# Performance work log

Hardware: AMD Instinct MI355X
Metric: run time of the kernel (lower is better)

The kernel has to match this reference:

```python
import jax, jax.numpy as jnp
from jax import lax

D_MODEL = 2048
BATCH = 4
SEQ = 2048
DEPTH = 2
DEC_BATCH = 128
DEC_SEQ = 4
PAST_LEN = 16384

HGRN_WIDTH = D_MODEL // 2
HGRN_HEAD_DIM = 128
HGRN_HEADS = HGRN_WIDTH // HGRN_HEAD_DIM
HGRN_CHUNK = 64
POOL_WIDTH = D_MODEL - HGRN_WIDTH
POOL_WINDOWS = (2, 4, 8, 16)
POOL_GROUPS = len(POOL_WINDOWS)
POOL_GROUP_DIM = POOL_WIDTH // POOL_GROUPS
POOL_BUF = max(POOL_WINDOWS) - 1
IN_PROJ_WIDTH = 4 * HGRN_WIDTH + POOL_WIDTH
PEER_HEADS = 8
PEER_N_KEYS = 128
PEER_N_EXPERTS = PEER_N_KEYS ** 2
PEER_TOPK = 16
PEER_QUERY_DIM = 256
PEER_HALF = PEER_QUERY_DIM // 2
PEER_BLOCK = 128
N_MOD = 6
EPS = 1e-6


def rmsnorm(x, g):
    xf = x.astype(jnp.float32)
    y = xf * lax.rsqrt(jnp.mean(xf * xf, axis=-1, keepdims=True) + EPS)
    return (y * g.astype(jnp.float32)).astype(x.dtype)


def modulate(x, shift, scale):
    return x * (1 + scale[:, None]) + shift[:, None]


def hgrn2_chunked(q, k, v, log_f, s0, chunk):
    dt = v.dtype
    B, T, H, DK = q.shape
    DV = v.shape[-1]
    n = -(-T // chunk)
    pad = n * chunk - T

    def prep(a):
        a = jnp.pad(a.astype(jnp.float32), ((0, 0), (0, pad), (0, 0), (0, 0)))
        return a.reshape(B, n, chunk, H, a.shape[-1]).swapaxes(0, 1)

    mask = jnp.tril(jnp.ones((chunk, chunk), dtype=bool))[None, :, :, None, None]

    def step(S, inp):
        qc, kc, vc, gc = inp
        G = jnp.cumsum(gc, axis=1)
        o_inter = jnp.einsum('bthk,bhkv->bthv', qc * jnp.exp(G), S)
        diff = G[:, :, None] - G[:, None, :]
        decay = jnp.exp(jnp.where(mask, diff, -jnp.inf))
        A = jnp.einsum('bthk,bshk,btshk->bths', qc, kc, decay)
        o_intra = jnp.einsum('bths,bshv->bthv', A, vc)
        g_end = G[:, -1]
        k_dec = kc * jnp.exp(g_end[:, None] - G)
        S_new = jnp.exp(g_end)[..., None] * S + jnp.einsum('bshk,bshv->bhkv', k_dec, vc)
        return S_new, o_inter + o_intra

    S_fin, o = lax.scan(step, s0.astype(jnp.float32), (prep(q), prep(k), prep(v), prep(log_f)))
    o = o.swapaxes(0, 1).reshape(B, n * chunk, H, DV)[:, :T]
    return o.astype(dt), S_fin.astype(s0.dtype)


def multiscale_pool(v, buf, start_pos):
    B, T, W = v.shape
    full = jnp.concatenate([buf.astype(v.dtype), v], axis=1)
    cs = jnp.pad(jnp.cumsum(full.astype(jnp.float32), axis=1), ((0, 0), (1, 0), (0, 0)))
    pos = start_pos + jnp.arange(T, dtype=jnp.int32)
    vf = v.astype(jnp.float32)
    outs = []
    for gi, w in enumerate(POOL_WINDOWS):
        sl = slice(gi * POOL_GROUP_DIM, (gi + 1) * POOL_GROUP_DIM)
        hi = cs[:, POOL_BUF + 1:POOL_BUF + 1 + T, sl]
        lo = cs[:, POOL_BUF + 1 - w:POOL_BUF + 1 - w + T, sl]
        cnt = jnp.minimum(w, pos + 1).astype(jnp.float32)
        outs.append((hi - lo) / cnt[None, :, None] - vf[..., sl])
    pooled = jnp.stack(outs, axis=2)
    return pooled, full[:, -POOL_BUF:]


def peer_ffn(h, wq, keys, u_tab, v_tab):
    B, T, D = h.shape
    N = B * T
    xt = h.reshape(N, D)
    qry = (xt @ wq).reshape(N, PEER_HEADS, 2, PEER_HALF).astype(jnp.float32)
    qry = qry * lax.rsqrt(jnp.mean(qry * qry, axis=-1, keepdims=True) + EPS)
    scores = jnp.einsum('nhpd,hpkd->nhpk', qry, keys.astype(jnp.float32))
    s1, i1 = lax.top_k(scores[:, :, 0], PEER_TOPK)
    s2, i2 = lax.top_k(scores[:, :, 1], PEER_TOPK)
    cand = (s1[..., :, None] + s2[..., None, :]).reshape(N, PEER_HEADS, PEER_TOPK * PEER_TOPK)
    cidx = (i1[..., :, None] * PEER_N_KEYS + i2[..., None, :]).reshape(N, PEER_HEADS, PEER_TOPK * PEER_TOPK)
    top_s, top_pos = lax.top_k(cand, PEER_TOPK)
    eidx = jnp.take_along_axis(cidx, top_pos, axis=-1)
    gate = jax.nn.softmax(top_s, axis=-1).astype(h.dtype)
    nb = -(-N // PEER_BLOCK)
    pad = nb * PEER_BLOCK - N
    xb = jnp.pad(xt, ((0, pad), (0, 0))).reshape(nb, PEER_BLOCK, D)
    eb = jnp.pad(eidx, ((0, pad), (0, 0), (0, 0))).reshape(nb, PEER_BLOCK, PEER_HEADS, PEER_TOPK)
    gb = jnp.pad(gate, ((0, pad), (0, 0), (0, 0))).reshape(nb, PEER_BLOCK, PEER_HEADS, PEER_TOPK)

    def block(args):
        xs, es, gs = args
        u = u_tab[es]
        a = jax.nn.gelu(jnp.einsum('bd,bhkd->bhk', xs, u), approximate=False) * gs
        return jnp.einsum('bhk,bhkd->bd', a, v_tab[es])

    out = lax.map(block, (xb, eb, gb)).reshape(nb * PEER_BLOCK, D)[:N]
    return out.reshape(B, T, D)


def hybrid_layer(x, c, hgrn_state, pool_buf, start_pos, lb, w_ada, b_ada, norm1_g, norm2_g,
                 w_in, w_out, hgrn_norm_g, pool_w, pool_b, pool_scale,
                 peer_wq, peer_keys, peer_u, peer_v):
    B, T, D = x.shape
    mod = jax.nn.silu(c) @ w_ada + b_ada
    sh1, sc1, g1, sh2, sc2, g2 = jnp.split(mod, N_MOD, axis=-1)
    h = modulate(rmsnorm(x, norm1_g), sh1, sc1)
    z = h @ w_in
    zq, zf, zi, zg, zp = jnp.split(
        z, [HGRN_WIDTH, 2 * HGRN_WIDTH, 3 * HGRN_WIDTH, 4 * HGRN_WIDTH], axis=-1)

    def heads(a):
        return a.reshape(B, T, HGRN_HEADS, HGRN_HEAD_DIM)

    q = jax.nn.silu(heads(zq))
    zf32 = heads(zf).astype(jnp.float32)
    lbh = lb.reshape(HGRN_HEADS, HGRN_HEAD_DIM).astype(jnp.float32)
    log_f = jnp.logaddexp(jnp.log(lbh), jnp.log1p(-lbh) + jax.nn.log_sigmoid(zf32))
    k = (1 - lbh) * jax.nn.sigmoid(-zf32)
    o, new_state = hgrn2_chunked(q, k, heads(zi), log_f, hgrn_state, min(HGRN_CHUNK, T))
    o_a = (rmsnorm(o, hgrn_norm_g) * jax.nn.silu(heads(zg))).reshape(B, T, HGRN_WIDTH)

    pooled, new_buf = multiscale_pool(zp, pool_buf, start_pos)
    pooled = pooled.astype(x.dtype)
    o_b = (jnp.einsum('btgi,gio->btgo', pooled, pool_w)
           + pool_b.reshape(POOL_GROUPS, POOL_GROUP_DIM)) * pool_scale.reshape(POOL_GROUPS, POOL_GROUP_DIM)
    o_b = o_b.reshape(B, T, POOL_WIDTH)

    mix = jnp.concatenate([o_a, o_b], axis=-1) @ w_out
    x = x + g1[:, None] * mix

    h2 = modulate(rmsnorm(x, norm2_g), sh2, sc2)
    x = x + g2[:, None] * peer_ffn(h2, peer_wq, peer_keys, peer_u, peer_v)
    return x, new_state, new_buf


def setup_inputs(seed: int = 0) -> dict:
    key = jax.random.key(seed)
    ks = jax.random.split(key, 24)

    def nrm(k, shape, scale):
        return jax.random.normal(k, shape, jnp.float32) * scale

    D = D_MODEL
    return {
        "x_prompt": nrm(ks[0], (BATCH, SEQ, D), 1.0),
        "x_sample": nrm(ks[1], (DEC_BATCH, DEC_SEQ, D), 1.0),
        "c_prompt": nrm(ks[2], (BATCH, D), 1.0),
        "c_sample": nrm(ks[3], (DEC_BATCH, D), 1.0),
        "state_hgrn": nrm(ks[4], (DEPTH, DEC_BATCH, HGRN_HEADS, HGRN_HEAD_DIM, HGRN_HEAD_DIM), 0.2),
        "state_pool": nrm(ks[5], (DEPTH, DEC_BATCH, POOL_BUF, POOL_WIDTH), 1.0),
        "w_ada": nrm(ks[6], (DEPTH, D, N_MOD * D), 0.5 * D ** -0.5),
        "b_ada": nrm(ks[7], (DEPTH, N_MOD * D), 0.01),
        "norm1_g": 1.0 + nrm(ks[8], (DEPTH, D), 0.02),
        "norm2_g": 1.0 + nrm(ks[9], (DEPTH, D), 0.02),
        "w_in": nrm(ks[10], (DEPTH, D, IN_PROJ_WIDTH), D ** -0.5),
        "w_out": nrm(ks[11], (DEPTH, D, D), D ** -0.5),
        "lb_logits": nrm(ks[12], (DEPTH, HGRN_WIDTH), 1.0),
        "hgrn_norm_g": 1.0 + nrm(ks[13], (DEPTH, HGRN_HEAD_DIM), 0.02),
        "pool_w": nrm(ks[14], (DEPTH, POOL_GROUPS, POOL_GROUP_DIM, POOL_GROUP_DIM), POOL_GROUP_DIM ** -0.5),
        "pool_b": nrm(ks[15], (DEPTH, POOL_WIDTH), 0.01),
        "pool_scale": 1.0 + nrm(ks[16], (DEPTH, POOL_WIDTH), 0.02),
        "peer_wq": nrm(ks[17], (DEPTH, D, PEER_HEADS * PEER_QUERY_DIM), D ** -0.5),
        "peer_keys": nrm(ks[18], (DEPTH, PEER_HEADS, 2, PEER_N_KEYS, PEER_HALF), PEER_HALF ** -0.5),
        "peer_u": nrm(ks[19], (DEPTH, PEER_N_EXPERTS, D), D ** -0.5),
        "peer_v": nrm(ks[20], (DEPTH, PEER_N_EXPERTS, D), PEER_HEADS ** -0.5),
        "final_g": 1.0 + nrm(ks[21], (D,), 0.02),
        "w_ada_final": nrm(ks[22], (D, 2 * D), 0.5 * D ** -0.5),
        "b_ada_final": nrm(ks[23], (2 * D,), 0.01),
    }


def reference(x_prompt, x_sample, c_prompt, c_sample, state_hgrn, state_pool,
              w_ada, b_ada, norm1_g, norm2_g, w_in, w_out, lb_logits, hgrn_norm_g,
              pool_w, pool_b, pool_scale, peer_wq, peer_keys, peer_u, peer_v,
              final_g, w_ada_final, b_ada_final):
    lb_all = jnp.cumsum(jax.nn.softmax(lb_logits.astype(jnp.float32), axis=0), axis=0)
    lb_all = lb_all - lb_all[0:1]

    zero_state = jnp.zeros((BATCH, HGRN_HEADS, HGRN_HEAD_DIM, HGRN_HEAD_DIM), x_prompt.dtype)
    zero_buf = jnp.zeros((BATCH, POOL_BUF, POOL_WIDTH), x_prompt.dtype)

    xp, xs = x_prompt, x_sample
    sp_list, bp_list, ss_list, bs_list = [], [], [], []
    for l in range(DEPTH):
        w = (lb_all[l], w_ada[l], b_ada[l], norm1_g[l], norm2_g[l], w_in[l], w_out[l],
             hgrn_norm_g[l], pool_w[l], pool_b[l], pool_scale[l],
             peer_wq[l], peer_keys[l], peer_u[l], peer_v[l])
        xp, sp, bp = hybrid_layer(xp, c_prompt, zero_state, zero_buf, 0, *w)
        xs, ss, bs = hybrid_layer(xs, c_sample, state_hgrn[l], state_pool[l], PAST_LEN, *w)
        sp_list.append(sp)
        bp_list.append(bp)
        ss_list.append(ss)
        bs_list.append(bs)

    def final_norm(x, c):
        mod = jax.nn.silu(c) @ w_ada_final + b_ada_final
        sh, sc = jnp.split(mod, 2, axis=-1)
        return modulate(rmsnorm(x, final_g), sh, sc)

    y_prompt = final_norm(xp, c_prompt)
    y_sample = final_norm(xs, c_sample)
    return (y_prompt, y_sample, jnp.stack(sp_list), jnp.stack(bp_list), jnp.stack(ss_list), jnp.stack(bs_list))
```

## Files before the change

### kernel.hip

```cpp
#ifndef HIPEMU
#include <hip/hip_runtime.h>
#include <cstdio>
#endif
#include <stdint.h>

#ifndef CFG_PB
#define CFG_PB 4
#define CFG_SEQ 2048
#define CFG_DB 128
#endif

#ifdef HIPEMU
#define DEV inline
#define LAS
#define READLANE_I(v, l) emu_readlane((v), (l))
#define READLANE_F(v, l) emu_readlane_f((v), (l))
#define MFMA_BF16(a, b, c) emu_mfma_bf16_16x16x32((a), (b), (c))
#define MFMA_F32(a, b, c) emu_mfma_f32_16x16x4((a), (b), (c))
#define __expf expf
#define __logf logf
#else
#define DEV __device__ __forceinline__
#define LAS __attribute__((address_space(3)))
#define READLANE_I(v, l) __builtin_amdgcn_readlane((v), (l))
// ... 288 lines not shown
    const size_t kstep = (size_t)(BK * 2);
    const size_t hstep = (size_t)HALF * K * 2;
    const size_t tstep = 2 * hstep;
    const unsigned ldsw = (unsigned)wid * 1024u;
    const int aoff = lds_byte(wr * 64 + fr, fq * 8), boff = lds_byte(wc * 32 + fr, fq * 8);
#define PG8_SA(b, h) (((b) * 2 + (h)) * HTB)
#define PG8_SB(b, h) ((4 + (b) * 2 + (h)) * HTB)
#define PG8_STAGE(bufoff, gbase, voff) do { _Pragma("unroll") for (int _i = 0; _i < 2; ++_i) \
        __builtin_amdgcn_global_load_lds((const unsigned*)((const char*)(gbase) + (voff)[_i]), (LAS unsigned*)(lds + (bufoff) + ldsw + _i * 8192), 16, 0, 0); } while (0)
#define PG8_LDA(dst, b, h) do { _Pragma("unroll") for (int m = 0; m < 4; ++m) _Pragma("unroll") for (int k = 0; k < 2; ++k) dst[m][k] = *(const LAS bf16x8*)(lds + PG8_SA(b, h) + aoff + m * 2048 + k * 1024); } while (0)
#define PG8_LDB(dst, b, h) do { _Pragma("unroll") for (int n = 0; n < 2; ++n) _Pragma("unroll") for (int k = 0; k < 2; ++k) dst[n][k] = *(const LAS bf16x8*)(lds + PG8_SB(b, h) + boff + n * 2048 + k * 1024); } while (0)
#define PG8_MMA(ai, bj, At, Bt) do { __builtin_amdgcn_s_setprio(1); _Pragma("unroll") for (int m = 0; m < 4; ++m) _Pragma("unroll") for (int n = 0; n < 2; ++n) _Pragma("unroll") for (int k = 0; k < 2; ++k) \
        acc[ai][bj][m][n] = __builtin_amdgcn_mfma_f32_16x16x32_bf16(Bt[n][k], At[m][k], acc[ai][bj][m][n], 0, 0, 0); __builtin_amdgcn_s_setprio(0); } while (0)
#define PG8_WAIT_V(n) asm volatile("s_waitcnt vmcnt(" #n ")" ::: "memory")
#define PG8_WAIT_L(n) asm volatile("s_waitcnt lgkmcnt(" #n ")" ::: "memory")
#define PG8_BAR __builtin_amdgcn_s_barrier()
#define PG8_SCHED __builtin_amdgcn_sched_barrier(0)
    Unit cur, nxt; int ui = 0;
    if (!S.next(0, cur)) return;
    f32x4 acc[2][2][4][2];
#pragma unroll
    for (int a = 0; a < 2; ++a)
#pragma unroll
        for (int b = 0; b < 2; ++b)
#pragma unroll
            for (int m = 0; m < 4; ++m)
#pragma unroll
                for (int n = 0; n < 2; ++n) acc[a][b][m][n] = (f32x4){0.f, 0.f, 0.f, 0.f};
    bf16x8 At[4][2], B0[2][2], B1[2][2];
    const char* cA = (const char*)g.A + (size_t)cur.pm * tstep; const char* cB = (const char*)g.Bt + (size_t)cur.pn * tstep;
    S.a_ready(cur);
    PG8_STAGE(PG8_SB(0, 0), cB, voffB); PG8_STAGE(PG8_SA(0, 0), cA, voffA); PG8_STAGE(PG8_SB(0, 1), cB + hstep, voffB); PG8_STAGE(PG8_SA(0, 1), cA + hstep, voffA);
    if (wr == 1) PG8_BAR;
    PG8_WAIT_V(4); PG8_BAR;
    PG8_STAGE(PG8_SB(1, 0), cB + kstep, voffB); PG8_STAGE(PG8_SA(1, 0), cA + kstep, voffA); PG8_STAGE(PG8_SB(1, 1), cB + hstep + kstep, voffB);
    PG8_WAIT_V(6); PG8_BAR;
    for (;;) {
        const bool has_next = S.next(ui + 1, nxt);
        const char* nA = has_next ? (const char*)g.A + (size_t)nxt.pm * tstep : cA; const char* nB = has_next ? (const char*)g.Bt + (size_t)nxt.pn * tstep : cB;
        for (int t = 0; t < nt; t += 2) {
            const bool last = (t == nt - 2);
            const char* a1 = cA + (size_t)(t + 1) * kstep;
            const char* a2 = last ? nA : cA + (size_t)(t + 2) * kstep; const char* b2 = last ? nB : cB + (size_t)(t + 2) * kstep;
            const char* a3 = a2 + kstep; const char* b3 = b2 + kstep;
            if (last && has_next) S.a_ready(nxt);
            PG8_LDB(B0, 0, 0); PG8_SCHED; PG8_LDA(At, 0, 0); PG8_STAGE(PG8_SA(1, 1), a1 + hstep, voffA);
            PG8_WAIT_L(8); PG8_BAR; PG8_WAIT_L(0); PG8_MMA(0, 0, At, B0); PG8_BAR; PG8_SCHED;
            PG8_LDB(B1, 0, 1); PG8_STAGE(PG8_SB(0, 0), b2, voffB);
            PG8_BAR; PG8_WAIT_L(0); PG8_MMA(0, 1, At, B1); PG8_BAR;
            PG8_LDA(At, 0, 1); PG8_STAGE(PG8_SA(0, 0), a2, voffA);
            PG8_BAR; PG8_WAIT_L(0); PG8_MMA(1, 0, At, B0); PG8_BAR; PG8_SCHED;
            PG8_STAGE(PG8_SB(0, 1), b2 + hstep, voffB);
            PG8_WAIT_V(6); PG8_BAR; PG8_MMA(1, 1, At, B1); PG8_BAR;
            PG8_LDB(B0, 1, 0); PG8_SCHED; PG8_LDA(At, 1, 0); PG8_STAGE(PG8_SA(0, 1), a2 + hstep, voffA);
            PG8_WAIT_L(8); PG8_BAR; PG8_WAIT_L(0); PG8_MMA(0, 0, At, B0); PG8_BAR; PG8_SCHED;
            PG8_LDB(B1, 1, 1); PG8_STAGE(PG8_SB(1, 0), b3, voffB);
            PG8_BAR; PG8_WAIT_L(0); PG8_MMA(0, 1, At, B1); PG8_BAR;
            PG8_LDA(At, 1, 1); PG8_STAGE(PG8_SA(1, 0), a3, voffA);
            PG8_BAR; PG8_WAIT_L(0); PG8_MMA(1, 0, At, B0); PG8_BAR; PG8_SCHED;
            PG8_STAGE(PG8_SB(1, 1), b3 + hstep, voffB);
            PG8_WAIT_V(6); PG8_BAR; PG8_MMA(1, 1, At, B1); PG8_BAR;
        }
        { int tz = threadIdx.x; asm volatile("" : "+v"(tz)); const int wz = tz >> 6, lz = tz & 63;
          E(acc, cur, wz >> 2, wz & 3, lz & 15, lz >> 4); } S.done(cur);
        if (!has_next) break;
#pragma unroll
        for (int a = 0; a < 2; ++a)
#pragma unroll
            for (int b = 0; b < 2; ++b)
#pragma unroll
                for (int m = 0; m < 4; ++m)
#pragma unroll
                    for (int n = 0; n < 2; ++n) acc[a][b][m][n] = (f32x4){0.f, 0.f, 0.f, 0.f};
        cur = nxt; cA = nA; cB = nB; ++ui;
    }
    PG8_WAIT_V(0);
    if (wr == 0) PG8_BAR;
    PG8_BAR;
#undef PG8_SA
#undef PG8_SB
#undef PG8_STAGE
#undef PG8_LDA
#undef PG8_LDB
#undef PG8_MMA
#undef PG8_WAIT_V
#undef PG8_WAIT_L
#undef PG8_BAR
#undef PG8_SCHED
}
#endif
}

constexpr int MBIG = (NP / 256) * 256;
template <class F> DEV void small_gemm(const bf16_t* A, const bf16_t* Bt, int K, unsigned char* lds, const F& f) {
    const int tid = threadIdx.x, lane = tid & 63, w = tid >> 6, g = lane >> 4, c16 = lane & 15;
    const int tiles_m = (NTOK - MBIG + 63) / 64, ntiles = tiles_m * 32, kw = K / 8;
    float* part = (float*)lds;
    for (int tl = blockIdx.x; tl < ntiles; tl += gridDim.x) {
        const int r0 = MBIG + (tl / 32) * 64, n0 = (tl % 32) * 64;
        f32x4 acc[4][4];
#pragma unroll
        for (int i = 0; i < 4; ++i)
#pragma unroll
            for (int j = 0; j < 4; ++j) acc[i][j] = (f32x4){0.f, 0.f, 0.f, 0.f};
        for (int k0 = w * kw; k0 < (w + 1) * kw; k0 += 128) {
            bf16x8 af[4][4], bfr[4][4];
#pragma unroll
            for (int u = 0; u < 4; ++u)
#pragma unroll
                for (int i = 0; i < 4; ++i) { int arow = r0 + 16 * i + c16; if (arow >= MPAD) arow = MPAD - 1;
                    af[u][i] = *(const bf16x8*)(A + (size_t)arow * K + k0 + 32 * u + 8 * g); bfr[u][i] = *(const bf16x8*)(Bt + (size_t)(n0 + 16 * i + c16) * K + k0 + 32 * u + 8 * g); }
#pragma unroll
            for (int u = 0; u < 4; ++u)
#pragma unroll
                for (int i = 0; i < 4; ++i)
#pragma unroll
                    for (int j = 0; j < 4; ++j) acc[i][j] = MFMA_BF16(af[u][i], bfr[u][j], acc[i][j]);
        }
#pragma unroll
        for (int i = 0; i < 4; ++i)
#pragma unroll
            for (int j = 0; j < 4; ++j)
#pragma unroll
                for (int r = 0; r < 4; ++r) part[(w * 64 + 16 * i + 4 * g + r) * 68 + 16 * j + c16] = acc[i][j][r];
        __syncthreads();
        {
            const int row = tid >> 3, c8 = (tid & 7) * 8; f32x4 s0 = (f32x4){0.f, 0.f, 0.f, 0.f}, s1 = s0;
#pragma unroll
            for (int ww = 0; ww < 8; ++ww) { s0 += *(const f32x4*)(part + (ww * 64 + row) * 68 + c8); s1 += *(const f32x4*)(part + (ww * 64 + row) * 68 + c8 + 4); }
            if (r0 + row < NTOK) f(r0 + row, n0 + c8, s0, s1);
        }
        __syncthreads();
    }
}
struct SmallResid { const float* xlo; const float* xhi; const bf16_t* x16; const float* gmod; bf16_t* out;
    DEV void operator()(int row, int col, f32x4 v0, f32x4 v1) const { const float* gr = gmod + (size_t)tok_batch(row) * MODW + col; f32x4 x0, x1;
        if (x16) { const u32x4 xw = *(const u32x4*)(x16 + (size_t)row * D + col); x0 = (f32x4){lo16(xw.x), hi16(xw.x), lo16(xw.y), hi16(xw.y)}; x1 = (f32x4){lo16(xw.z), hi16(xw.z), lo16(xw.w), hi16(xw.w)}; }
        else { const float* xr = (row < NP ? xlo + (size_t)row * D : xhi + (size_t)(row - NP) * D) + col; x0 = *(const f32x4*)xr; x1 = *(const f32x4*)(xr + 4); }
        const f32x4 o0 = x0 + *(const f32x4*)gr * v0, o1 = x1 + *(const f32x4*)(gr + 4) * v1;
        u32x4 ow; ow.x = pack2(o0[0], o0[1]); ow.y = pack2(o0[2], o0[3]); ow.z = pack2(o1[0], o1[1]); ow.w = pack2(o1[2], o1[3]); *(u32x4*)(out + (size_t)row * D + col) = ow; } };
struct SmallF32 { float* out; DEV void operator()(int row, int col, f32x4 v0, f32x4 v1) const { float* o = out + (size_t)row * D + col; *(f32x4*)o = v0; *(f32x4*)(o + 4) = v1; } };

DEV void transpose_tile(const float* src, int ld_src, bf16_t* dst, int ld_dst, float* tile) {
    const int tid = threadIdx.x;
#pragma unroll
    for (int i = 0; i < 2; ++i) { const int idx = tid + i * 512, r = idx >> 4, c4 = idx & 15; const f32x4 v = *(const f32x4*)(src + (size_t)r * ld_src + c4 * 4);
        float* t = tile + r * 65 + c4 * 4; t[0] = v[0]; t[1] = v[1]; t[2] = v[2]; t[3] = v[3]; }
    __syncthreads();
    const int n = tid >> 3, kg = tid & 7; const float* t = tile + (kg * 8) * 65 + n;
    u32x4 w; w.x = pack2(t[0], t[65]); w.y = pack2(t[2 * 65], t[3 * 65]); w.z = pack2(t[4 * 65], t[5 * 65]); w.w = pack2(t[6 * 65], t[7 * 65]);
    *(u32x4*)(dst + (size_t)n * ld_dst + kg * 8) = w;
    __syncthreads();
}
DEV int cvt_job_tiles(int j) { const int K = j < 9 ? 2048 : 256; const int N = j < 2 ? NMOD : (j == 2 ? 2 * D : (j < 5 ? ZW : (j < 9 ? D : 256))); return (K / 64) * (N / 64); }
constexpr int TBL_SLOT = 10240, TBL_VP1 = 4 * NE - 2 * TBL_SLOT;
DEV int gemm_in_idle_blocks() { const int nwg = (MPAD / 256) * (ZW / 256), G = (int)gridDim.x, rounds = (nwg + G - 1) / G, full = nwg - (rounds - 1) * G; return G - full; }
DEV bool tbl_deferred() { return gemm_in_idle_blocks() >= 32; }
DEV void table_row_to_fp8(const Params& p, int vr, int lane) {
    const int l = vr / (2 * NE), which = (vr % (2 * NE)) / NE, e = vr % NE, rr = l * NE + e;
    const float* src = (which ? p.peer_v : p.peer_u) + (size_t)rr * D;
    f32x4 v[8]; float am = 0.f;
#pragma unroll
    for (int k = 0; k < 8; ++k) { v[k] = *(const f32x4*)(src + 4 * lane + 256 * k); am = fmaxf(am, fmaxf(fmaxf(fabsf(v[k][0]), fabsf(v[k][1])), fmaxf(fabsf(v[k][2]), fabsf(v[k][3])))); }
    am = wave_max(am);
    unsigned char* tab = (which ? p.v8 : p.u8) + (size_t)l * NE * (D / 2);
    const float sc = am > 0.f ? 6.0f / am : 1.0f;
#pragma unroll
    for (int k = 0; k < 8; ++k) *(unsigned short*)(tab + ((size_t)k * NE + e) * 128 + 2 * lane) = (unsigned short)fp4x4_enc(v[k][0] * sc, v[k][1] * sc, v[k][2] * sc, v[k][3] * sc);
    if (lane == 0) (which ? p.sv : p.su)[rr] = am > 0.f ? am * (1.0f / 6.0f) : 1.0f;
}
DEV void phase_tbl_slot(const Params& p, int l) {
    const int idle = gemm_in_idle_blocks(), first = (int)gridDim.x - idle;
    if (idle < 32 || (int)blockIdx.x < first) return;
    const int gw = ((int)blockIdx.x - first) * 8 + wave_id(), nw = idle * 8, lo = TBL_VP1 + l * TBL_SLOT;
    for (int vr = lo + gw; vr < lo + TBL_SLOT; vr += nw) table_row_to_fp8(p, vr, threadIdx.x & 63);
}
DEV void phase_convert(const Params& p, unsigned char* lds, int part) {
    float* tile = (float*)lds;
    const int tid = threadIdx.x;
    const int q_lo = part == 0 ? 0 : 3, q_hi = part == 0 ? 3 : 17;
    int total = 0;
#pragma unroll
    for (int q = 0; q < 17; ++q) if (q >= q_lo && q < q_hi) total += cvt_job_tiles(q);
    for (int tl = blockIdx.x; tl < total; tl += gridDim.x) {
        int j = 0, loc = 0, base = 0;
#pragma unroll
        for (int q = 0; q < 17; ++q) if (q >= q_lo && q < q_hi) { const int cnt = cvt_job_tiles(q); if (tl >= base && tl < base + cnt) { j = q; loc = tl - base; } base += cnt; }
        const float* src; bf16_t* dst; int K = 2048, N;
        if (j < 2) { N = NMOD; src = p.w_ada + (size_t)j * 2048 * NMOD; dst = p.wt_ada + (size_t)j * NMOD * 2048; }
        else if (j == 2) { N = 2 * D; src = p.w_ada_final; dst = p.wt_ada + (size_t)2 * NMOD * 2048; }
        else if (j < 5) { N = ZW; src = p.w_in + (size_t)(j - 3) * 2048 * ZW; dst = p.wt_in + (size_t)(j - 3) * ZW * 2048; }
        else if (j < 7) { N = D; src = p.w_out + (size_t)(j - 5) * D * D; dst = p.wt_out + (size_t)(j - 5) * D * D; }
        else if (j < 9) { N = D; src = p.peer_wq + (size_t)(j - 7) * D * D; dst = p.wt_q + (size_t)(j - 7) * D * D; }
        else { K = 256; N = 256; src = p.pool_w + (size_t)(j - 9) * 65536; dst = p.wt_pool + (size_t)(j - 9) * 65536; }
        const int ntn = N / 64, kt = loc / ntn, nt = loc % ntn;
        transpose_tile(src + (size_t)kt * 64 * N + nt * 64, N, dst + (size_t)nt * 64 * K + kt * 64, K, tile);
    }
    const size_t gt = (size_t)blockIdx.x * 512 + tid, gs = (size_t)gridDim.x * 512;
    if (part == 1) {
        constexpr int NADA = MODW / 256;
        const int vend = tbl_deferred() ? TBL_VP1 : 4 * NE, R1 = (vend / 8) * 7;
        const bool uneven = (int)gridDim.x > NADA + 16;
        for (int seg = 0; seg < 2; ++seg) {
            int gw, nw, r_lo, r_hi;
            if (!uneven) { if (seg) break; gw = blockIdx.x * 8 + wave_id(); nw = gridDim.x * 8; r_lo = 0; r_hi = vend; }
            else if (seg == 0) { gw = blockIdx.x * 8 + wave_id(); nw = gridDim.x * 8; r_lo = 0; r_hi = R1; }
            else { if ((int)blockIdx.x < NADA) break; gw = ((int)blockIdx.x - NADA) * 8 + wave_id(); nw = ((int)gridDim.x - NADA) * 8; r_lo = R1; r_hi = vend; }
            for (int vr = r_lo + gw; vr < r_hi; vr += nw) table_row_to_fp8(p, vr, tid & 63);
        }
    }
    if (part == 0) for (size_t i = gt; i < (size_t)256 * D / 8; i += gs) {
        const int row = (int)(i / (D / 8)), c8 = (int)(i % (D / 8)) * 8; u32x4 w = (u32x4){0u, 0u, 0u, 0u};
        if (row < NC) { const float* s = (row < PB ? p.c_prompt + (size_t)row * D : p.c_sample + (size_t)(row - PB) * D) + c8;
            const f32x4 a = *(const f32x4*)s, b = *(const f32x4*)(s + 4);
            w.x = pack2(siluf_(a[0]), siluf_(a[1])); w.y = pack2(siluf_(a[2]), siluf_(a[3])); w.z = pack2(siluf_(b[0]), siluf_(b[1])); w.w = pack2(siluf_(b[2]), siluf_(b[3])); }
        *(u32x4*)(p.csil + i * 8) = w;
    }
}

DEV void phase_norm(const Params& p, const float* xlo, const float* xhi, const bf16_t* x16, const float* gn, int sh_off, int sc_off, bf16_t* obf, float* of32) {
    const int lane = threadIdx.x & 63, gw = blockIdx.x * 8 + wave_id(), nw = gridDim.x * 8;
    for (int t = gw; t < NTOK; t += nw) {
        const float* xr = x16 ? nullptr : (t < NP ? xlo + (size_t)t * D : xhi + (size_t)(t - NP) * D);
        const float* mrow = p.modbuf + (size_t)tok_batch(t) * MODW;
        f32x4 v[8]; float ss = 0.f;
#pragma unroll
        for (int c = 0; c < 4; ++c) { const int col = c * 512 + lane * 8;
            if (x16) { const u32x4 xw = *(const u32x4*)(x16 + (size_t)t * D + col); v[2 * c] = (f32x4){lo16(xw.x), hi16(xw.x), lo16(xw.y), hi16(xw.y)}; v[2 * c + 1] = (f32x4){lo16(xw.z), hi16(xw.z), lo16(xw.w), hi16(xw.w)}; }
            else { v[2 * c] = *(const f32x4*)(xr + col); v[2 * c + 1] = *(const f32x4*)(xr + col + 4); }
#pragma unroll
            for (int j = 0; j < 4; ++j) ss += v[2 * c][j] * v[2 * c][j] + v[2 * c + 1][j] * v[2 * c + 1][j]; }
        ss = wave_sum(ss);
        const float rstd = rsqrtf(ss * (1.0f / D) + EPS);
#pragma unroll
        for (int c = 0; c < 4; ++c) { const int col = c * 512 + lane * 8; f32x4 y[2];
#pragma unroll
            for (int q = 0; q < 2; ++q) { const f32x4 g4 = *(const f32x4*)(gn + col + 4 * q), sc = *(const f32x4*)(mrow + sc_off + col + 4 * q), sh = *(const f32x4*)(mrow + sh_off + col + 4 * q);
                y[q] = (v[2 * c + q] * rstd) * g4 * (sc + 1.0f) + sh; }
            if (obf) { u32x4 w; w.x = pack2(y[0][0], y[0][1]); w.y = pack2(y[0][2], y[0][3]); w.z = pack2(y[1][0], y[1][1]); w.w = pack2(y[1][2], y[1][3]); *(u32x4*)(obf + (size_t)t * D + col) = w; }
            else { *(f32x4*)(of32 + (size_t)t * D + col) = y[0]; *(f32x4*)(of32 + (size_t)t * D + col + 4) = y[1]; }
        }
    }
}

namespace hg {
constexpr int QS = 136, VS = 72;
constexpr int O_QT = 0, O_QH = O_QT + 64 * QS * 2, O_KT = O_QH + 64 * QS * 2, O_KDT = O_KT + 160 * QS * 2, O_VT = O_KDT + 128 * VS * 2,
              O_AB = O_VT + 128 * VS * 2, O_GS = O_AB + 64 * VS * 2, O_END = O_GS + 4 * 128 * 4;
constexpr int OS = 132;
static_assert(O_END <= 163840 - 64, "HGRN LDS layout too large");
constexpr int NCHUNK = SEQ / 64, NUNIT = PB * HH * NCHUNK;
}
DEV int kt_rowbase(int i) { return i == 0 ? 0 : (i == 1 ? 16 : (i == 2 ? 48 : 96)); }

DEV void hgrn_pre_unit(const Params& p, int l, int unit, unsigned char* lds) {
    using namespace hg;
    const int tid = threadIdx.x, lane = tid & 63, w = tid >> 6, g = lane >> 4, c16 = lane & 15;
    const int c = unit % NCHUNK, bh = unit / NCHUNK, b = bh / HH, h = bh % HH;
    bf16_t* Qt = (bf16_t*)(lds + O_QT); bf16_t* Qh = (bf16_t*)(lds + O_QH); bf16_t* Kt = (bf16_t*)(lds + O_KT);
    bf16_t* Kdt = (bf16_t*)(lds + O_KDT); bf16_t* Vt = (bf16_t*)(lds + O_VT); bf16_t* Ab = (bf16_t*)(lds + O_AB); float* Gs = (float*)(lds + O_GS);
    const int kk = tid & 127, sj = tid >> 7;
    float lbv = 0.f;
    if (l > 0) lbv = sigmoidf_(p.lb_logits[HH * HD + h * HD + kk] - p.lb_logits[h * HD + kk]);
    const float oml = 1.0f - lbv;
    for (int i = tid; i < 64 * VS / 2; i += 512) ((unsigned*)Ab)[i] = 0u;
    const size_t row0 = (size_t)b * SEQ + c * 64;
    float Gl[16], qv[16], kv[16];
    {
        const bf16_t* zr = p.z + (row0 + sj * 16) * ZW + h * HD + kk;
        unsigned short zq16[16], zf16[16], zi16[16];
#pragma unroll
        for (int s = 0; s < 16; ++s) { zq16[s] = zr[(size_t)s * ZW]; zf16[s] = zr[(size_t)s * ZW + 1024]; zi16[s] = zr[(size_t)s * ZW + 2048]; }
        float run = 0.f; unsigned vpk[8];
#pragma unroll
        for (int s = 0; s < 16; ++s) {
            const float zq = bf2f(zq16[s]), zf = fminf(fmaxf(bf2f(zf16[s]), -80.f), 80.f);
            const float e = __expf(-zf), sg = 1.0f / (1.0f + e);
            const float f = lbv + oml * sg;
            run += __logf(f); Gl[s] = run;
            kv[s] = oml * (e * sg);
            qv[s] = siluf_(zq);
            if (s & 1) vpk[s >> 1] |= (unsigned)zi16[s] << 16; else vpk[s >> 1] = zi16[s];
        }
        Gs[sj * 128 + kk] = run;
        *(u32x4*)(Vt + kk * VS + sj * 16) = (u32x4){vpk[0], vpk[1], vpk[2], vpk[3]}; *(u32x4*)(Vt + kk * VS + sj * 16 + 8) = (u32x4){vpk[4], vpk[5], vpk[6], vpk[7]};
    }
    __syncthreads();
    float Gend;
    {
        const float g0 = Gs[kk], g1 = Gs[128 + kk], g2 = Gs[256 + kk], g3 = Gs[384 + kk];
        float Gb[4]; Gb[0] = 0.f; Gb[1] = g0; Gb[2] = g0 + g1; Gb[3] = g0 + g1 + g2; Gend = Gb[3] + g3;
        const float Gbj = sj == 0 ? Gb[0] : (sj == 1 ? Gb[1] : (sj == 2 ? Gb[2] : Gb[3]));
        const float eGb = __expf(Gbj);
        unsigned kd[8]; unsigned qh[8];
#pragma unroll
        for (int s = 0; s < 16; ++s) {
            const int t = sj * 16 + s;
            const float q1 = qv[s] * __expf(Gl[s]);
            Qt[t * QS + kk] = (bf16_t)f2bf(q1);
            const unsigned qhv = f2bf(q1 * eGb);
            Qh[t * QS + kk] = (bf16_t)qhv;
#pragma unroll
            for (int i = 0; i < 4; ++i) if (i >= sj) Kt[(kt_rowbase(i) + t) * QS + kk] = (bf16_t)f2bf(kv[s] * __expf(fminf(Gb[i] - Gbj - Gl[s], 60.f)));
            const unsigned kdv = f2bf(kv[s] * __expf(Gend - Gbj - Gl[s]));
            if (s & 1) kd[s >> 1] |= kdv << 16; else kd[s >> 1] = kdv;
        }
        *(u32x4*)(Kdt + kk * VS + sj * 16) = (u32x4){kd[0], kd[1], kd[2], kd[3]}; *(u32x4*)(Kdt + kk * VS + sj * 16 + 8) = (u32x4){kd[4], kd[5], kd[6], kd[7]};
        if (sj == 0) p.hg_gam[(size_t)unit * HD + kk] = __expf(Gend);
    }
    __syncthreads();
    {
        const int t = tid >> 3, part = tid & 7;
        const u32x4 a = *(const u32x4*)(Qh + t * QS + 16 * part), b2 = *(const u32x4*)(Qh + t * QS + 16 * part + 8);
        bf16_t* dst = p.hg_qh + (row0 + t) * 1024 + h * HD + 16 * part; *(u32x4*)dst = a; *(u32x4*)(dst + 8) = b2;
    }
    for (int blk = w; blk < 10; blk += 8) {
        int bi, bjj;
        if (blk == 0) { bi = 0; bjj = 0; } else if (blk < 3) { bi = 1; bjj = blk - 1; } else if (blk < 6) { bi = 2; bjj = blk - 3; } else { bi = 3; bjj = blk - 6; }
        f32x4 acc = (f32x4){0.f, 0.f, 0.f, 0.f};
#pragma unroll
        for (int ks = 0; ks < 4; ++ks) {
            const bf16x8 a = *(const bf16x8*)(Qt + (16 * bi + c16) * QS + 32 * ks + 8 * g);
            const bf16x8 bb = *(const bf16x8*)(Kt + (kt_rowbase(bi) + 16 * bjj + c16) * QS + 32 * ks + 8 * g);
            acc = MFMA_BF16(a, bb, acc);
        }
#pragma unroll
        for (int r = 0; r < 4; ++r) { const int tl = 4 * g + r; float v = acc[r]; if (bi == bjj && c16 > tl) v = 0.f; Ab[(16 * bi + tl) * VS + 16 * bjj + c16] = (bf16_t)f2bf(v); }
    }
    __syncthreads();
    {
        u32x2* oin = (u32x2*)(p.hg_oin + (size_t)unit * 64 * 128);
#pragma unroll
        for (int tt = 0; tt < 4; ++tt) {
            f32x4 acc = (f32x4){0.f, 0.f, 0.f, 0.f};
#pragma unroll
            for (int ks = 0; ks < 2; ++ks) {
                const bf16x8 a = *(const bf16x8*)(Ab + (16 * tt + c16) * VS + 32 * ks + 8 * g);
                const bf16x8 bb = *(const bf16x8*)(Vt + (16 * w + c16) * VS + 32 * ks + 8 * g);
                acc = MFMA_BF16(a, bb, acc);
            }
            oin[(tt * 8 + w) * 64 + lane] = (u32x2){pack2(acc[0], acc[1]), pack2(acc[2], acc[3])};
        }
        u32x2* ds = (u32x2*)(p.hg_ds + (size_t)unit * 128 * 128);
#pragma unroll
        for (int vt = 0; vt < 8; ++vt) {
            f32x4 acc = (f32x4){0.f, 0.f, 0.f, 0.f};
#pragma unroll
            for (int ks = 0; ks < 2; ++ks) {
                const bf16x8 a = *(const bf16x8*)(Kdt + (16 * w + c16) * VS + 32 * ks + 8 * g);
                const bf16x8 bb = *(const bf16x8*)(Vt + (16 * vt + c16) * VS + 32 * ks + 8 * g);
                acc = MFMA_BF16(a, bb, acc);
            }
            ds[(w * 8 + vt) * 64 + lane] = (u32x2){pack2(acc[0], acc[1]), pack2(acc[2], acc[3])};
        }
// ... 440 lines not shown
DEV void peer_fetch_v(const Params& p, int l, int t, int col, int g8, PeerTokV& k) {
    const u32x4* ep = (const u32x4*)(p.eidx + (size_t)t * 128 + 16 * g8); k.e0 = ep[0]; k.e1 = ep[1];
    const u32x4* ap = (const u32x4*)(p.ab16 + (size_t)t * 128 + 16 * g8); k.a0 = ap[0]; k.a1 = ap[1];
    k.x1 = *(const u32x2*)(p.xa + (size_t)t * D + col); k.g2 = *(const f32x4*)(p.modbuf + (size_t)tok_batch(t) * MODW + l * NMOD + 5 * D + col);
}
DEV void phase_peer_v(const Params& p, int l, unsigned char* lds) {
    const int lane = threadIdx.x & 63, w = wave_id(), j8 = lane & 7, g8 = lane >> 3;
    const bool b3 = (g8 & 1) != 0, b4 = (g8 & 2) != 0, b5 = (g8 & 4) != 0;
    const PeerDeal dl = peer_deal();
    const unsigned char* V = p.v8 + (size_t)l * NE * (D / 2);
    for (int xs = dl.xs_first; xs < 8; xs += dl.xs_step) {
        const int col = 256 * xs + 32 * j8 + (b3 ? 16 : 0) + (b4 ? 8 : 0) + (b5 ? 4 : 0);
        const unsigned char* Vs = V + (size_t)xs * NE * 128; const unsigned joff = 16u * (unsigned)j8;
        PeerTokV nx; if (dl.t_begin + w < dl.t_end) peer_fetch_v(p, l, dl.t_begin + w, col, g8, nx);
        for (int t = dl.t_begin + w; t < dl.t_end; t += 8) {
            const PeerTokV cu = nx;
            const unsigned ew[8] = {cu.e0.x, cu.e0.y, cu.e0.z, cu.e0.w, cu.e1.x, cu.e1.y, cu.e1.z, cu.e1.w}; unsigned ev[16];
#pragma unroll
            for (int i = 0; i < 8; ++i) { ev[2 * i] = ew[i] & 0xffffu; ev[2 * i + 1] = ew[i] >> 16; }
            u32x4 q[16];
#pragma unroll
            for (int i = 0; i < 16; ++i) q[i] = *(const u32x4*)(Vs + (ev[i] * 128u + joff));
            if (t + 8 < dl.t_end) peer_fetch_v(p, l, t + 8, col, g8, nx);
            const unsigned aw[8] = {cu.a0.x, cu.a0.y, cu.a0.z, cu.a0.w, cu.a1.x, cu.a1.y, cu.a1.z, cu.a1.w}; float av[16];
#pragma unroll
            for (int i = 0; i < 8; ++i) { av[2 * i] = lo16(aw[i]); av[2 * i + 1] = hi16(aw[i]); }
            f32x2 acc2[16];
#pragma unroll
            for (int k = 0; k < 16; ++k) acc2[k] = (f32x2){0.f, 0.f};
#pragma unroll
            for (int i = 0; i < 16; ++i) { f32x2 dq[16]; fp4x32_dec2(q[i], dq); const f32x2 a2v = (f32x2){av[i], av[i]};
#pragma unroll
                for (int k = 0; k < 16; ++k) acc2[k] = __builtin_elementwise_fma(a2v, dq[k], acc2[k]); }
            float acc[32];
#pragma unroll
            for (int k = 0; k < 16; ++k) { acc[2 * k] = acc2[k][0]; acc[2 * k + 1] = acc2[k][1]; }
            float q16[16], q8[8], q4[4];
#pragma unroll
            for (int k = 0; k < 16; ++k) { const float keep = b3 ? acc[16 + k] : acc[k], send = b3 ? acc[k] : acc[16 + k]; q16[k] = keep + DPP_XOR8(send); }
#pragma unroll
            for (int k = 0; k < 8; ++k) q8[k] = xsum16(q16[k], q16[8 + k]);
#pragma unroll
            for (int k = 0; k < 4; ++k) q4[k] = xsum32(q8[k], q8[4 + k]);
            const f32x4 x1v = (f32x4){lo16(cu.x1.x), hi16(cu.x1.x), lo16(cu.x1.y), hi16(cu.x1.y)}; f32x4 o;
#pragma unroll
            for (int k = 0; k < 4; ++k) o[k] = x1v[k] + cu.g2[k] * q4[k];
            u32x2 ow; ow.x = pack2(o[0], o[1]); ow.y = pack2(o[2], o[3]); *(u32x2*)(p.xb + (size_t)t * D + col) = ow;
        }
    }
}

constexpr int N_PHASES = 27;
DEV int phase_class(int k) { return k < 2 ? k : (k == 26 ? 14 : 2 + (k - 2) % 12); }
#ifndef HIPEMU
#define XB_TMO      128
#define XB_XCNT(j)  (256  + 64 * (j))
#define XB_XSUB(j)  (1280 + 64 * (j))
#define XB_XGEN(j)  (2304 + 64 * (j))
#define XB_TOP      3328
#define XB_TOPGEN   3392
#define XCD_BAR_WORDS 3456
#define XB_SPIN_CAP (1u << 22)
__device__ __forceinline__ unsigned xb_ld(unsigned* p)              { return __hip_atomic_load(p, __ATOMIC_RELAXED, __HIP_MEMORY_SCOPE_AGENT); }
__device__ __forceinline__ unsigned xb_add(unsigned* p, unsigned v) { return __hip_atomic_fetch_add(p, v, __ATOMIC_RELAXED, __HIP_MEMORY_SCOPE_AGENT); }
__device__ __forceinline__ unsigned xb_xcc_id() { return (unsigned)__builtin_amdgcn_s_getreg((3 << 11) | 20) & 0xFu; }
#define XB_SPIN(cond, bar) do { unsigned _sp = 0; while (cond) { __builtin_amdgcn_s_sleep(1); \
    if ((++_sp & 255u) == 0u) { if (xb_ld(&(bar)[XB_TMO])) break; if (_sp > XB_SPIN_CAP) { atomicAdd(&(bar)[XB_TMO], 1u); break; } } } } while (0)
struct XcdBarrier { unsigned* bar; unsigned x; volatile LAS unsigned* st; };
__device__ __forceinline__ XcdBarrier xcd_barrier_post(unsigned* bar, volatile LAS unsigned* st) {
    XcdBarrier b; b.bar = bar; b.x = xb_xcc_id(); b.st = st;
    if (threadIdx.x == 0) (void)xb_add(&bar[XB_XCNT(b.x)], 1u);
    return b;
}
__device__ __forceinline__ void xcd_barrier_complete(unsigned* bar, unsigned x, unsigned& nloc, unsigned& nx) {
    const unsigned G = gridDim.x * gridDim.y * gridDim.z;
    unsigned sum, cnt, mine, sp = 0u;
    for (;;) {
        sum = 0u; cnt = 0u; mine = 0u;
#pragma unroll
        for (unsigned j = 0; j < 16; ++j) { const unsigned c = xb_ld(&bar[XB_XCNT(j)]); sum += c; cnt += (c > 0u) ? 1u : 0u; mine = (j == x) ? c : mine; }
        if (sum == G) break;
        __builtin_amdgcn_s_sleep(1);
        if ((++sp & 255u) == 0u) { if (xb_ld(&bar[XB_TMO])) break; if (sp > XB_SPIN_CAP) { atomicAdd(&bar[XB_TMO], 1u); break; } }
    }
    nloc = mine > 0u ? mine : 1u; nx = cnt > 0u ? cnt : 1u;
}
__device__ __forceinline__ void xcd_barrier(const XcdBarrier& b) {
    asm volatile("s_waitcnt vmcnt(0)" ::: "memory");
    __syncthreads();
    if (threadIdx.x == 0) {
        unsigned* bar = b.bar;
        __builtin_amdgcn_s_waitcnt(0);
        unsigned nloc = b.st[0], nx = b.st[1];
        if (nloc == 0u) { xcd_barrier_complete(bar, b.x, nloc, nx); b.st[0] = nloc; b.st[1] = nx; }
        const unsigned old = xb_add(&bar[XB_XSUB(b.x)], 1u);
        const unsigned gen = old / nloc;
        if (old + 1u == (gen + 1u) * nloc) {
            __builtin_amdgcn_fence(__ATOMIC_RELEASE, "agent");
            asm volatile("s_waitcnt vmcnt(0)" ::: "memory");
            const unsigned og = xb_add(&bar[XB_TOP], 1u);
            const unsigned tg = og / nx;
            if (og + 1u == (tg + 1u) * nx) xb_add(&bar[XB_TOPGEN], 1u);
            else XB_SPIN(xb_ld(&bar[XB_TOPGEN]) == tg, bar);
            __builtin_amdgcn_fence(__ATOMIC_ACQUIRE, "agent");
            xb_add(&bar[XB_XGEN(b.x)], 1u);
            asm volatile("s_waitcnt vmcnt(0)" ::: "memory");
        } else {
            XB_SPIN(xb_ld(&bar[XB_XGEN(b.x)]) == gen, bar);
            __builtin_amdgcn_fence(__ATOMIC_ACQUIRE, "agent");
            asm volatile("s_waitcnt vmcnt(0)" ::: "memory");
        }
    }
    __syncthreads();
}
#endif

constexpr int LDS_BYTES = 163840;
constexpr int LDS_BARW = LDS_BYTES - 16;

#ifndef PH_MASK
#define PH_MASK 0xFFFFFFFFu
#endif
#ifndef PROBE_DUP
#define PROBE_DUP 0u
#endif
#define DUP_N(k) (1 + (int)((PROBE_DUP >> phase_class(k)) & 1u))
#define PH_BIT(k) ((PH_MASK >> phase_class(k)) & 1u)
#ifdef HIPEMU
static void run_phase(const Params& pp, int ph, unsigned char* lds)
#define GRID_BAR() do {} while (0)
#define IN(k) (ph == (k))
#define GLDS lds
#define LOADP() const Params& p = pp
#else
typedef const __attribute__((address_space(4))) unsigned char* kargp_t;
__device__ __forceinline__ kargp_t karg_ptr() { kargp_t kp = (kargp_t)__builtin_amdgcn_kernarg_segment_ptr(); asm volatile("" : "+s"(kp)); return kp; }
#define LOADP() Params p; __builtin_memcpy(&p, karg_ptr(), sizeof(Params))
#define IN(k) (PH_BIT(k) && ph_lo <= (k) && (k) < ph_hi)
#define GLDS ((LAS unsigned char*)lds_raw)
__global__ void __launch_bounds__(512, 2) mega_fwd(Params p_unused)
#endif
{
#ifndef HIPEMU
    extern __shared__ __attribute__((aligned(16))) unsigned char lds_raw[];
    unsigned char* lds = lds_raw;
    if (threadIdx.x == 0) { *(volatile unsigned*)(lds_raw + LDS_BARW) = 0u; *(volatile unsigned*)(lds_raw + LDS_BARW + 4) = 0u; }
    __syncthreads();
    int ph_lo, ph_hi; XcdBarrier bar;
    { LOADP(); ph_lo = p.ph_lo; ph_hi = p.ph_hi; bar.bar = p.bar; bar.x = 0; bar.st = nullptr; }
    const bool multi = (ph_hi - ph_lo) > 1;
    if (multi) bar = xcd_barrier_post(bar.bar, (volatile LAS unsigned*)(lds_raw + LDS_BARW));
#define GRID_BAR() do { if (multi) xcd_barrier(bar); } while (0)
#endif
    if (IN(0)) { for (int rep = 0; rep < DUP_N(0); ++rep) { LOADP(); phase_convert(p, lds, 0); GRID_BAR(); } }
    if (IN(1)) {
        LOADP();
        pg8::Gemm g{p.csil, p.wt_ada, 256, MODW, D}; pg8::StaticOrder S; S.init(256, MODW, gridDim.x, blockIdx.x);
        pg8::EpiAda E{p.modbuf, p.b_ada, p.b_ada_final};
        pg8::gemm_phase<pg8::EpiAda, pg8::StaticOrder>(GLDS, g, S, E);
    }
    if (IN(1)) { LOADP(); phase_convert(p, lds, 1); GRID_BAR(); }
#define LAYER(l) do { \
        constexpr int base = 2 + 12 * (l); \
        if (IN(base + 0)) { for (int rep = 0; rep < DUP_N(base + 0); ++rep) { LOADP(); phase_norm(p, p.x_prompt, p.x_sample, (l) == 0 ? (const bf16_t*)nullptr : p.xb, p.norm1_g + (l) * D, (l) * NMOD + 0 * D, (l) * NMOD + 1 * D, p.hA, nullptr); GRID_BAR(); } } \
        if (IN(base + 1)) { for (int rep = 0; rep < DUP_N(base + 1); ++rep) { LOADP(); \
            pg8::Gemm g{p.hA, p.wt_in + (size_t)(l) * ZW * D, MPAD, ZW, D}; pg8::StaticOrder S; S.init(MPAD, ZW, gridDim.x, blockIdx.x); \
            pg8::EpiBf16 E{p.z, ZW}; \
            pg8::gemm_phase<pg8::EpiBf16, pg8::StaticOrder>(GLDS, g, S, E); } } \
        if (IN(base + 1)) { LOADP(); phase_tbl_slot(p, (l)); GRID_BAR(); } \
        if (IN(base + 2)) { for (int rep = 0; rep < DUP_N(base + 2); ++rep) { LOADP(); phase_mix1(p, (l), lds); GRID_BAR(); } } \
        if (IN(base + 3)) { for (int rep = 0; rep < DUP_N(base + 3); ++rep) { LOADP(); phase_mix2(p, (l)); GRID_BAR(); } } \
        if (IN(base + 4)) { LOADP(); phase_mix3(p, (l), lds); } \
        if (IN(base + 4)) { LOADP(); \
            pg8::Gemm g{p.pooled, p.wt_pool + (size_t)(l) * 1024 * 256, 4 * MPAD, 1024, 256}; pg8::PoolOrder S{(int)gridDim.x, (int)(gridDim.x - 1 - blockIdx.x)}; \
            pg8::EpiPool E{p.cat, p.pool_b + (l) * PW, p.pool_scale + (l) * PW}; \
            pg8::gemm_phase<pg8::EpiPool, pg8::PoolOrder>(GLDS, g, S, E); \
            GRID_BAR(); } \
        if (IN(base + 5)) { for (int rep = 0; rep < DUP_N(base + 5); ++rep) { LOADP(); \
            pg8::Gemm g{p.cat, p.wt_out + (size_t)(l) * D * D, MBIG, D, D}; pg8::StaticOrder S; S.init(MBIG, D, gridDim.x, blockIdx.x); \
            pg8::EpiResid E{p.x_prompt, p.x_sample, (l) == 0 ? (const bf16_t*)nullptr : p.xb, p.modbuf + (l) * NMOD + 2 * D, p.xa}; \
            pg8::gemm_phase<pg8::EpiResid, pg8::StaticOrder>(GLDS, g, S, E); \
            { SmallResid sf{E.xlo, E.xhi, E.x16, E.gmod, E.out}; small_gemm(p.cat, p.wt_out + (size_t)(l) * D * D, D, lds, sf); } \
            GRID_BAR(); } } \
        if (IN(base + 6)) { for (int rep = 0; rep < DUP_N(base + 6); ++rep) { LOADP(); phase_norm(p, nullptr, nullptr, p.xa, p.norm2_g + (l) * D, (l) * NMOD + 3 * D, (l) * NMOD + 4 * D, p.hB, nullptr); GRID_BAR(); } } \
        if (IN(base + 7)) { for (int rep = 0; rep < DUP_N(base + 7); ++rep) { LOADP(); \
            pg8::Gemm g{p.hB, p.wt_q + (size_t)(l) * D * D, MBIG, D, D}; pg8::StaticOrder S; S.init(MBIG, D, gridDim.x, blockIdx.x); \
            pg8::EpiF32 E{p.qry, D}; \
            pg8::gemm_phase<pg8::EpiF32, pg8::StaticOrder>(GLDS, g, S, E); \
            { SmallF32 sf{p.qry}; small_gemm(p.hB, p.wt_q + (size_t)(l) * D * D, D, lds, sf); } \
            GRID_BAR(); } } \
        if (IN(base + 8)) { for (int rep = 0; rep < DUP_N(base + 8); ++rep) { LOADP(); phase_select(p, (l), lds); GRID_BAR(); } } \
        if (IN(base + 9)) { for (int rep = 0; rep < DUP_N(base + 9); ++rep) { LOADP(); phase_peer_u(p, (l), lds); GRID_BAR(); } } \
        if (IN(base + 10)) { LOADP(); phase_peer_c(p, (l)); GRID_BAR(); } \
        if (IN(base + 11)) { for (int rep = 0; rep < DUP_N(base + 11); ++rep) { LOADP(); phase_peer_v(p, (l), lds); GRID_BAR(); } } \
    } while (0)
    LAYER(0);
    LAYER(1);
    if (IN(26)) { LOADP(); phase_norm(p, nullptr, nullptr, p.xb, p.final_g, 2 * NMOD, 2 * NMOD + D, nullptr, p.out + OFF_Y); }
#undef LAYER
#undef IN
#undef GRID_BAR
#undef GLDS
#undef LOADP
}

struct WsLayout { size_t bar, modbuf, csil, wt_ada, wt_in, wt_out, wt_q, wt_pool, u8, v8, su, sv, iscu, part, hg_oin, hg_ds, hg_gam, hg_qh, hg_sc, hA, hB, z, pooled, cat, xa, xb, qry, eidx, gate, ab16, end; };
static WsLayout ws_layout() {
    WsLayout L; size_t o = 0;
    auto take = [&](size_t bytes) { const size_t r = o; o += (bytes + 255) & ~(size_t)255; return r; };
    L.bar = take(16384);
    L.modbuf = take((size_t)256 * MODW * 4);
    L.csil = take((size_t)256 * D * 2);
    L.wt_ada = take((size_t)MODW * D * 2);
    L.wt_in = take((size_t)2 * ZW * D * 2);
    L.wt_out = take((size_t)2 * D * D * 2);
    L.wt_q = take((size_t)2 * D * D * 2);
    L.wt_pool = take((size_t)2 * 1024 * 256 * 2);
    L.u8 = take((size_t)2 * NE * D);
    L.v8 = take((size_t)2 * NE * D);
    L.su = take((size_t)2 * NE * 4);
    L.sv = take((size_t)2 * NE * 4);
    L.iscu = take((size_t)MPAD * 128 * 4);
    L.part = take((size_t)MPAD * 8 * 128 * 4);
    L.hg_oin = take((size_t)hg::NUNIT * 64 * 128 * 2);
    L.hg_ds = take((size_t)hg::NUNIT * 128 * 128 * 2);
    L.hg_gam = take((size_t)hg::NUNIT * 128 * 4);
    L.hg_qh = take((size_t)NP * 1024 * 2);
    L.hg_sc = take((size_t)hg::NUNIT * 128 * 128 * 2);
    L.hA = take((size_t)MPAD * D * 2);
    L.hB = take((size_t)MPAD * D * 2);
    L.z = take((size_t)MPAD * ZW * 2);
    L.pooled = take((size_t)4 * MPAD * 256 * 2);
    L.cat = take((size_t)MPAD * D * 2);
    L.xa = take((size_t)MPAD * D * 2);
    L.xb = take((size_t)MPAD * D * 2);
    L.qry = take((size_t)MPAD * D * 4);
    L.eidx = take((size_t)MPAD * 128 * 2);
    L.gate = take((size_t)MPAD * 128 * 4);
    L.ab16 = take((size_t)MPAD * 128 * 2);
    L.end = o;
    return L;
}
static void fill_params(Params& p, void* const* d_in, void* d_out, void* d_ws) {
    const float** f = (const float**)&p;
    for (int i = 0; i < 24; ++i) f[i] = (const float*)d_in[i];
    p.out = (float*)d_out;
    const WsLayout L = ws_layout(); unsigned char* w = (unsigned char*)d_ws;
    p.bar = (unsigned*)(w + L.bar); p.modbuf = (float*)(w + L.modbuf); p.csil = (bf16_t*)(w + L.csil); p.wt_ada = (bf16_t*)(w + L.wt_ada); p.wt_in = (bf16_t*)(w + L.wt_in);
    p.wt_out = (bf16_t*)(w + L.wt_out); p.wt_q = (bf16_t*)(w + L.wt_q); p.wt_pool = (bf16_t*)(w + L.wt_pool); p.u8 = w + L.u8; p.v8 = w + L.v8; p.su = (float*)(w + L.su); p.sv = (float*)(w + L.sv); p.iscu = (float*)(w + L.iscu); p.part = (float*)(w + L.part); p.hg_oin = (bf16_t*)(w + L.hg_oin); p.hg_ds = (bf16_t*)(w + L.hg_ds); p.hg_gam = (float*)(w + L.hg_gam); p.hg_qh = (bf16_t*)(w + L.hg_qh); p.hg_sc = (bf16_t*)(w + L.hg_sc);
    p.hA = (bf16_t*)(w + L.hA); p.hB = (bf16_t*)(w + L.hB); p.z = (bf16_t*)(w + L.z); p.pooled = (bf16_t*)(w + L.pooled); p.cat = (bf16_t*)(w + L.cat);
    p.xa = (bf16_t*)(w + L.xa); p.xb = (bf16_t*)(w + L.xb); p.qry = (float*)(w + L.qry); p.eidx = (unsigned short*)(w + L.eidx); p.gate = (float*)(w + L.gate); p.ab16 = (bf16_t*)(w + L.ab16);
}

#ifndef HIPEMU
#ifndef MK_ONE_LAUNCH
#define MK_ONE_LAUNCH 1
#endif
extern "C" void kernel_launch(void* const* d_in, const int* in_sizes, int n_in, void* d_out, int out_size, void* d_ws, size_t ws_size, hipStream_t stream) {
    static int grid = 0;
    if (grid == 0) {
        const WsLayout L = ws_layout();
        if (n_in != 24 || (size_t)out_size != OUT_TOTAL || ws_size < L.end) { fprintf(stderr, "kernel_launch: unexpected shapes (n_in %d, out %d, ws %zu < %zu)\n", n_in, out_size, ws_size, L.end); grid = -1; return; }
        int dev = 0, cus = 0, per_cu = 0;
        hipGetDevice(&dev); hipDeviceGetAttribute(&cus, hipDeviceAttributeMultiprocessorCount, dev);
        if (hipFuncSetAttribute((const void*)mega_fwd, hipFuncAttributeMaxDynamicSharedMemorySize, LDS_BYTES) != hipSuccess) { fprintf(stderr, "kernel_launch: hipFuncSetAttribute failed\n"); grid = -1; return; }
        hipOccupancyMaxActiveBlocksPerMultiprocessor(&per_cu, (const void*)mega_fwd, 512, LDS_BYTES);
        (void)hipGetLastError();
        if (per_cu < 1) fprintf(stderr, "kernel_launch: occupancy query says %d blocks per CU\n", per_cu);
        grid = cus;
    }
    if (grid < 0) return;
    Params p{};
    fill_params(p, d_in, d_out, d_ws);
    hipMemsetAsync(p.bar, 0, 16384, stream);
#if MK_ONE_LAUNCH
    p.ph_lo = 0; p.ph_hi = N_PHASES;
    hipLaunchKernelGGL(mega_fwd, dim3(grid), dim3(512), LDS_BYTES, stream, p);
#else
    for (int ph = 0; ph < N_PHASES; ++ph) { p.ph_lo = ph; p.ph_hi = ph + 1; hipLaunchKernelGGL(mega_fwd, dim3(grid), dim3(512), LDS_BYTES, stream, p); }
#endif
}
#endif
```

Before: 2.170 ms.

## Compute adaLN modulation GEMM directly from fp32 weights, skipping conversion phase

```diff
diff --git a/kernel.hip b/kernel.hip
--- a/kernel.hip
+++ b/kernel.hip
@@ -464,6 +464,45 @@
     *(u32x4*)(dst + (size_t)n * ld_dst + kg * 8) = w;
     __syncthreads();
 }
+constexpr int ADA_UNITS = MODW / 128, ADA_RT = (NC + 15) / 16, ADA_AS = 72;
+DEV void ada_direct_unit(const Params& p, int unit, unsigned char* lds) {
+    const int tid = threadIdx.x, lane = tid & 63, w = wave_id(), rho = lane & 15, gam = lane >> 4;
+    const int n0 = unit * 128;
+    const float* W; const float* bias; int ldw, cw;
+    if (n0 < NMOD) { W = p.w_ada; bias = p.b_ada; ldw = NMOD; cw = n0; }
+    else if (n0 < 2 * NMOD) { W = p.w_ada + (size_t)D * NMOD; bias = p.b_ada + NMOD; ldw = NMOD; cw = n0 - NMOD; }
+    else { W = p.w_ada_final; bias = p.b_ada_final; ldw = 2 * D; cw = n0 - 2 * NMOD; }
+    const float* wl = W + (size_t)(8 * gam) * ldw + cw + 16 * w + rho;
+    bf16_t* As = (bf16_t*)lds;
+    f32x4 acc[ADA_RT];
+#pragma unroll
+    for (int rt = 0; rt < ADA_RT; ++rt) acc[rt] = (f32x4){0.f, 0.f, 0.f, 0.f};
+    constexpr int NCH = D / 64, ACNT = (16 * ADA_RT * 16 + 511) / 512;
+    float wa[16], wb[16]; f32x4 cr[ACNT];
+#define ADA_WLOAD(dst, kc_) do { const float* wq_ = wl + (size_t)(64 * (kc_)) * ldw; _Pragma("unroll") for (int s2 = 0; s2 < 2; ++s2) _Pragma("unroll") for (int j = 0; j < 8; ++j) dst[8 * s2 + j] = wq_[(size_t)(32 * s2 + j) * ldw]; } while (0)
+#define ADA_CLOAD(kc_) do { _Pragma("unroll") for (int u = 0; u < ACNT; ++u) { const int i = tid + 512 * u, r = i >> 4, k4 = (i & 15) * 4; cr[u] = (f32x4){0.f, 0.f, 0.f, 0.f}; \
+        if (r < NC) cr[u] = *(const f32x4*)((r < PB ? p.c_prompt + (size_t)r * D : p.c_sample + (size_t)(r - PB) * D) + 64 * (kc_) + k4); } } while (0)
+#define ADA_CHUNK(wreg, kc_) do { bf16_t* Ab = As + ((kc_) & 1) * (16 * ADA_RT * ADA_AS); \
+        _Pragma("unroll") for (int u = 0; u < ACNT; ++u) { const int i = tid + 512 * u, r = i >> 4, k4 = (i & 15) * 4; \
+            if (i < 16 * ADA_RT * 16) { u32x2 pk; pk.x = pack2(siluf_(cr[u][0]), siluf_(cr[u][1])); pk.y = pack2(siluf_(cr[u][2]), siluf_(cr[u][3])); *(u32x2*)(Ab + r * ADA_AS + k4) = pk; } } \
+        if ((kc_) + 1 < NCH) ADA_CLOAD((kc_) + 1); \
+        u32x4 bw[2]; _Pragma("unroll") for (int s2 = 0; s2 < 2; ++s2) { bw[s2].x = pack2(wreg[8 * s2], wreg[8 * s2 + 1]); bw[s2].y = pack2(wreg[8 * s2 + 2], wreg[8 * s2 + 3]); bw[s2].z = pack2(wreg[8 * s2 + 4], wreg[8 * s2 + 5]); bw[s2].w = pack2(wreg[8 * s2 + 6], wreg[8 * s2 + 7]); } \
+        if ((kc_) + 2 < NCH) ADA_WLOAD(wreg, (kc_) + 2); \
+        __syncthreads(); \
+        _Pragma("unroll") for (int s2 = 0; s2 < 2; ++s2) { const bf16x8 bf = __builtin_bit_cast(bf16x8, bw[s2]); \
+            _Pragma("unroll") for (int rt = 0; rt < ADA_RT; ++rt) { const bf16x8 af = *(const bf16x8*)(Ab + (16 * rt + rho) * ADA_AS + 32 * s2 + 8 * gam); acc[rt] = MFMA_BF16(af, bf, acc[rt]); } } } while (0)
+    ADA_WLOAD(wa, 0); ADA_WLOAD(wb, 1); ADA_CLOAD(0);
+    for (int kc = 0; kc < NCH; kc += 2) { ADA_CHUNK(wa, kc); ADA_CHUNK(wb, kc + 1); }
+#undef ADA_WLOAD
+#undef ADA_CLOAD
+#undef ADA_CHUNK
+    const float bv = bias[cw + 16 * w + rho];
+#pragma unroll
+    for (int rt = 0; rt < ADA_RT; ++rt)
+#pragma unroll
+        for (int r = 0; r < 4; ++r) { const int row = 16 * rt + 4 * gam + r; if (row < NC) p.modbuf[(size_t)row * MODW + n0 + 16 * w + rho] = acc[rt][r] + bv; }
+    __syncthreads();
+}
 DEV int cvt_job_tiles(int j) { const int K = j < 9 ? 2048 : 256; const int N = j < 2 ? NMOD : (j == 2 ? 2 * D : (j < 5 ? ZW : (j < 9 ? D : 256))); return (K / 64) * (N / 64); }
 constexpr int TBL_SLOT = 10240, TBL_VP1 = 4 * NE - 2 * TBL_SLOT;
 DEV int gemm_in_idle_blocks() { const int nwg = (MPAD / 256) * (ZW / 256), G = (int)gridDim.x, rounds = (nwg + G - 1) / G, full = nwg - (rounds - 1) * G; return G - full; }
@@ -510,8 +549,8 @@
     }
     const size_t gt = (size_t)blockIdx.x * 512 + tid, gs = (size_t)gridDim.x * 512;
     if (part == 1) {
-        constexpr int NADA = MODW / 256;
-        const int vend = tbl_deferred() ? TBL_VP1 : 4 * NE, R1 = (vend / 8) * 7;
+        constexpr int NADA = ADA_UNITS;
+        const int vend = tbl_deferred() ? TBL_VP1 : 4 * NE, R1 = vend - 2048;
         const bool uneven = (int)gridDim.x > NADA + 16;
         for (int seg = 0; seg < 2; ++seg) {
             int gw, nw, r_lo, r_hi;
@@ -1258,13 +1297,7 @@
     if (multi) bar = xcd_barrier_post(bar.bar, (volatile LAS unsigned*)(lds_raw + LDS_BARW));
 #define GRID_BAR() do { if (multi) xcd_barrier(bar); } while (0)
 #endif
-    if (IN(0)) { for (int rep = 0; rep < DUP_N(0); ++rep) { LOADP(); phase_convert(p, lds, 0); GRID_BAR(); } }
-    if (IN(1)) {
-        LOADP();
-        pg8::Gemm g{p.csil, p.wt_ada, 256, MODW, D}; pg8::StaticOrder S; S.init(256, MODW, gridDim.x, blockIdx.x);
-        pg8::EpiAda E{p.modbuf, p.b_ada, p.b_ada_final};
-        pg8::gemm_phase<pg8::EpiAda, pg8::StaticOrder>(GLDS, g, S, E);
-    }
+    if (IN(0)) { for (int rep = 0; rep < DUP_N(0); ++rep) { LOADP(); for (int u = blockIdx.x; u < ADA_UNITS; u += gridDim.x) ada_direct_unit(p, u, lds); } }
     if (IN(1)) { LOADP(); phase_convert(p, lds, 1); GRID_BAR(); }
 #define LAYER(l) do { \
         constexpr int base = 2 + 12 * (l); \
```

New measurement: 2.114 ms. -2.6%, faster.
